# Kernel tuning notes

Hardware: AMD Instinct MI355X
Metric: run time of the kernel (lower is better)

Reference implementation:

```python
import math
import jax
import jax.numpy as jnp
from jax import lax
import numpy as np

D_MODEL = 1024
BATCH = 8
SEQ = 8192
DEPTH = 4

CTX_LEN = 256
GRID_W = 64
ROPE_BASE = 10000.0
NORM_EPS = 1e-6

MLA_HEADS = 6
MLA_NOPE = 64
MLA_ROPE = 32
MLA_QK = MLA_NOPE + MLA_ROPE
MLA_V = 64
MLA_Q_RANK = 384
MLA_KV_RANK = 256
DENSE_BLOCK = 128

S5_GROUPS = 16
S5_GROUP_CH = 16
S5_CH = S5_GROUPS * S5_GROUP_CH
S5_STATE = 64

SWA_HEADS = 6
SWA_KV_HEADS = 2
SWA_HEAD_DIM = 64
SWA_WINDOW = 128
SWA_BLOCK = 128

MIX_W = MLA_HEADS * MLA_V + S5_CH + SWA_HEADS * SWA_HEAD_DIM
IN_SPLITS = (MLA_Q_RANK, MLA_KV_RANK, MLA_ROPE, S5_CH,
             SWA_HEADS * SWA_HEAD_DIM, SWA_KV_HEADS * SWA_HEAD_DIM, SWA_KV_HEADS * SWA_HEAD_DIM)
IN_W = sum(IN_SPLITS)
IN_OFFSETS = tuple(int(o) for o in np.cumsum(IN_SPLITS)[:-1])

D_FF = 2816


F32 = jnp.float32


def rms_norm(x, g):
    xf = x.astype(F32)
    y = xf * lax.rsqrt(jnp.mean(xf * xf, axis=-1, keepdims=True) + NORM_EPS)
    return (y * g.astype(F32)).astype(x.dtype)


def axial_rope_tables(rows, cols, rot_dim):
    n_freq = rot_dim // 4
    inv = ROPE_BASE ** (-jnp.arange(n_freq, dtype=F32) / n_freq)
    ang = jnp.concatenate([rows.astype(F32)[:, None] * inv[None, :],
                           cols.astype(F32)[:, None] * inv[None, :]], axis=-1)
    return jnp.cos(ang), jnp.sin(ang)


def apply_rope(x, tables):
    cos, sin = tables
    cos = cos[None, :, None, :].astype(x.dtype)
    sin = sin[None, :, None, :].astype(x.dtype)
    x1, x2 = jnp.split(x, 2, axis=-1)
    return jnp.concatenate([x1 * cos - x2 * sin, x1 * sin + x2 * cos], axis=-1)


def mla_queries(c_q, g_lora, w_uq, g_qk, rope):
    b, t, _ = c_q.shape
    q = (rms_norm(c_q, g_lora) @ w_uq).reshape(b, t, MLA_HEADS, MLA_QK)
    q = rms_norm(q, g_qk)
    if rope is not None:
        q = jnp.concatenate([q[..., :MLA_NOPE], apply_rope(q[..., MLA_NOPE:], rope)], axis=-1)
    return q


def mla_keys_values(c_kv, k_rope, g_lora, w_ukv, g_qk, rope):
    b, t, _ = c_kv.shape
    kv = (rms_norm(c_kv, g_lora) @ w_ukv).reshape(b, t, MLA_HEADS, MLA_NOPE + MLA_V)
    k_nope, v = kv[..., :MLA_NOPE], kv[..., MLA_NOPE:]
    k_r = jnp.broadcast_to(k_rope[:, :, None, :], (b, t, MLA_HEADS, MLA_ROPE))
    k = rms_norm(jnp.concatenate([k_nope, k_r], axis=-1), g_qk)
    if rope is not None:
        k = jnp.concatenate([k[..., :MLA_NOPE], apply_rope(k[..., MLA_NOPE:], rope)], axis=-1)
    return k, v


def mla_latent_attention(q, k_lat, v_lat, k_ctx, v_ctx):
    b, t, h, _ = q.shape
    keys = jnp.concatenate([k_lat, k_ctx], axis=1)
    vals = jnp.concatenate([v_lat, v_ctx], axis=1)
    n_blk = t // DENSE_BLOCK
    q_blocks = jnp.moveaxis(q.reshape(b, n_blk, DENSE_BLOCK, h, MLA_QK), 1, 0)

    def one_block(qb):
        s = jnp.einsum('bqhd,bkhd->bhqk', qb, keys).astype(F32) * (MLA_QK ** -0.5)
        p = jax.nn.softmax(s, axis=-1).astype(vals.dtype)
        return jnp.einsum('bhqk,bkhd->bqhd', p, vals)

    out = lax.map(one_block, q_blocks)
    return jnp.moveaxis(out, 0, 1).reshape(b, t, h * MLA_V)


def mla_context_attention(q, k, v):
    b, t, h, _ = q.shape
    s = jnp.einsum('bqhd,bkhd->bhqk', q, k).astype(F32) * (MLA_QK ** -0.5)
    p = jax.nn.softmax(s, axis=-1).astype(v.dtype)
    return jnp.einsum('bhqk,bkhd->bqhd', p, v).reshape(b, t, h * MLA_V)


def s5_discretize(a_re, a_im, log_dt, b_re, b_im):
    lam = lax.complex(a_re.astype(F32), a_im.astype(F32))
    dt = jnp.exp(log_dt.astype(F32))[:, None]
    a_bar = jnp.exp(lam * dt)
    b_mat = lax.complex(b_re.astype(F32), b_im.astype(F32))
    b_bar = ((a_bar - 1.0) / lam)[:, :, None] * b_mat
    return a_bar, b_bar


def _linear_recurrence_combine(e1, e2):
    a1, b1 = e1
    a2, b2 = e2
    return a1 * a2, a2[:, None] * b1 + b2


def s5_scan(u, a_bar, b_bar, h0, reverse):
    bu = jnp.einsum('btgh,gph->tbgp', u.astype(jnp.complex64), b_bar)
    if h0 is not None:
        bu = bu.at[-1 if reverse else 0].add(a_bar * h0)
    a = jnp.broadcast_to(a_bar, (bu.shape[0],) + a_bar.shape)
    _, h = lax.associative_scan(_linear_recurrence_combine, (a, bu), reverse=reverse, axis=0)
    return h


def s5_readout(h, c_mat):
    return jnp.real(jnp.einsum('tbgp,ghp->btgh', h, c_mat))


def s5_bidirectional(u_lat, u_ctx, a_re, a_im, log_dt, b_re, b_im, c_re, c_im, d_skip, w_glu, b_glu,
                     need_ctx):
    b, t, _ = u_lat.shape
    n_ctx = u_ctx.shape[1]
    ul = u_lat.astype(F32)
    uc = u_ctx.astype(F32)
    ul_g = ul.reshape(b, t, S5_GROUPS, S5_GROUP_CH)
    uc_g = uc.reshape(b, n_ctx, S5_GROUPS, S5_GROUP_CH)
    d32 = d_skip.astype(F32)
    y_lat = d32 * ul
    y_ctx = d32 * uc if need_ctx else None
    for direction in range(2):
        reverse = direction == 1
        a_bar, b_bar = s5_discretize(a_re[direction], a_im[direction], log_dt[direction],
                                     b_re[direction], b_im[direction])
        c_mat = lax.complex(c_re[direction].astype(F32), c_im[direction].astype(F32))
        h_ctx = s5_scan(uc_g, a_bar, b_bar, None, reverse)
        h0 = h_ctx[0] if reverse else h_ctx[-1]
        h_lat = s5_scan(ul_g, a_bar, b_bar, h0, reverse)
        y_lat = y_lat + s5_readout(h_lat, c_mat).reshape(b, t, S5_CH)
        if need_ctx:
            y_ctx = y_ctx + s5_readout(h_ctx, c_mat).reshape(b, n_ctx, S5_CH)

    def half_glu(y):
        z = jax.nn.gelu(y)
        return z * jax.nn.sigmoid(z @ w_glu.astype(F32) + b_glu.astype(F32))

    out_lat = half_glu(y_lat).astype(u_lat.dtype)
    out_ctx = half_glu(y_ctx).astype(u_ctx.dtype) if need_ctx else None
    return out_lat, out_ctx


def swa_queries(q_raw, g_qk, rope):
    b, t, _ = q_raw.shape
    q = rms_norm(q_raw.reshape(b, t, SWA_HEADS, SWA_HEAD_DIM), g_qk)
    return apply_rope(q, rope) if rope is not None else q


def swa_keys_values(k_raw, v_raw, g_qk, rope):
    b, t, _ = k_raw.shape
    k = rms_norm(k_raw.reshape(b, t, SWA_KV_HEADS, SWA_HEAD_DIM), g_qk)
    if rope is not None:
        k = apply_rope(k, rope)
    return k, v_raw.reshape(b, t, SWA_KV_HEADS, SWA_HEAD_DIM)


def swa_latent_attention(q, k, v, k_ctx, v_ctx, sink):
    b, t, h, d = q.shape
    blk = SWA_BLOCK
    n_blk = t // blk
    rep = h // SWA_KV_HEADS
    n_ctx = k_ctx.shape[1]
    qb = q.reshape(b, n_blk, blk, SWA_KV_HEADS, rep, d)

    def band(z):
        zp = jnp.pad(z, ((0, 0), (blk, blk), (0, 0), (0, 0))).reshape(b, n_blk + 2, blk, SWA_KV_HEADS, d)
        return jnp.concatenate([zp[:, :-2], zp[:, 1:-1], zp[:, 2:]], axis=2)

    kb, vb = band(k), band(v)
    q_pos = jnp.arange(n_blk)[:, None] * blk + jnp.arange(blk)[None, :]
    k_pos = jnp.arange(n_blk)[:, None] * blk - blk + jnp.arange(3 * blk)[None, :]
    rel = k_pos[:, None, :] - q_pos[:, :, None]
    valid = (jnp.abs(rel) <= SWA_WINDOW) & (k_pos[:, None, :] >= 0) & (k_pos[:, None, :] < t)
    scale = d ** -0.5
    s_band = jnp.einsum('bnqgrd,bnkgd->bngrqk', qb, kb).astype(F32) * scale
    s_band = jnp.where(valid[None, :, None, None], s_band, -jnp.inf)
    s_ctx = jnp.einsum('bnqgrd,blgd->bngrql', qb, k_ctx).astype(F32) * scale
    s_sink = jnp.broadcast_to(sink.astype(F32).reshape(SWA_KV_HEADS, rep)[None, None, :, :, None, None],
                              s_ctx.shape[:-1] + (1,))
    p = jax.nn.softmax(jnp.concatenate([s_sink, s_ctx, s_band], axis=-1), axis=-1).astype(v.dtype)
    out = (jnp.einsum('bngrql,blgd->bnqgrd', p[..., 1:1 + n_ctx], v_ctx)
           + jnp.einsum('bngrqk,bnkgd->bnqgrd', p[..., 1 + n_ctx:], vb))
    return out.reshape(b, t, h * d)


def swa_context_attention(q, k, v, sink):
    b, t, h, d = q.shape
    rep = h // SWA_KV_HEADS
    qg = q.reshape(b, t, SWA_KV_HEADS, rep, d)
    s = jnp.einsum('bqgrd,bkgd->bgrqk', qg, k).astype(F32) * (d ** -0.5)
    s_sink = jnp.broadcast_to(sink.astype(F32).reshape(SWA_KV_HEADS, rep)[None, :, :, None, None],
                              s.shape[:-1] + (1,))
    p = jax.nn.softmax(jnp.concatenate([s_sink, s], axis=-1), axis=-1)[..., 1:].astype(v.dtype)
    return jnp.einsum('bgrqk,bkgd->bqgrd', p, v).reshape(b, t, h * d)


def conv_ffn(h, w_up, conv_w, conv_b, w_down):
    u = h @ w_up
    up = jnp.pad(u, ((0, 0), (1, 1), (0, 0)))
    u = up[:, :-2] * conv_w[0] + up[:, 1:-1] * conv_w[1] + up[:, 2:] * conv_w[2] + conv_b
    a, g = jnp.split(u, 2, axis=-1)
    return (jax.nn.silu(g) * a) @ w_down


def setup_inputs(seed: int = 0) -> dict:
    key = jax.random.key(seed)
    keys = iter(jax.random.split(key, 48))

    def nrm(shape, scale):
        return scale * jax.random.normal(next(keys), shape, F32)

    L, D = DEPTH, D_MODEL
    G, P, Hg = S5_GROUPS, S5_STATE, S5_GROUP_CH
    state_idx = jnp.arange(P, dtype=F32)
    return {
        'x': nrm((BATCH, SEQ, D), 1.0),
        'c': nrm((BATCH, D), 1.0),
        'ctx': nrm((BATCH, CTX_LEN, D), 1.0),
        'c_ctx': nrm((D,), 1.0),
        'w_mod': nrm((L, D, 6 * D), 0.5 * D ** -0.5),
        'b_mod': nrm((L, 6 * D), 0.01),
        'norm1': 1.0 + nrm((L, D), 0.1),
        'w_in': nrm((L, D, IN_W), D ** -0.5),
        'mla_q_lora_g': 1.0 + nrm((L, MLA_Q_RANK), 0.1),
        'mla_w_uq': nrm((L, MLA_Q_RANK, MLA_HEADS * MLA_QK), MLA_Q_RANK ** -0.5),
        'mla_kv_lora_g': 1.0 + nrm((L, MLA_KV_RANK), 0.1),
        'mla_w_ukv': nrm((L, MLA_KV_RANK, MLA_HEADS * (MLA_NOPE + MLA_V)), MLA_KV_RANK ** -0.5),
        'mla_q_norm': 1.0 + nrm((L, MLA_QK), 0.1),
        'mla_k_norm': 1.0 + nrm((L, MLA_QK), 0.1),
        's5_a_re': -0.5 + nrm((L, 2, G, P), 0.01),
        's5_a_im': math.pi * state_idx + nrm((L, 2, G, P), 0.01),
        's5_log_dt': jax.random.uniform(next(keys), (L, 2, G), F32, math.log(1e-3), math.log(1e-1)),
# ... rest of the reference not shown
```

## Files before the change

### kernel.hip

```cpp
#include <hip/hip_runtime.h>
#include <hip/hip_cooperative_groups.h>
#include <cstdio>
#include <cstdint>
namespace cg = cooperative_groups;

typedef unsigned short u16;
typedef short bf16x8 __attribute__((ext_vector_type(8)));
typedef short s16x4 __attribute__((ext_vector_type(4)));
typedef float f32x16 __attribute__((ext_vector_type(16)));
typedef float f32x4 __attribute__((ext_vector_type(4)));
typedef float f32x2 __attribute__((ext_vector_type(2)));
typedef unsigned u32x4 __attribute__((ext_vector_type(4)));
typedef unsigned u32x2 __attribute__((ext_vector_type(2)));
typedef __bf16 bf16x2_t __attribute__((ext_vector_type(2)));
#define DI __device__ __forceinline__
#define LAS __attribute__((address_space(3)))

constexpr int DM = 1024, NBATCH = 8, TLAT = 8192, NLAYER = 4, TCTX = 256;
constexpr int MLAT = NBATCH * TLAT, MCTX = NBATCH * TCTX, MTOT = MLAT + MCTX;
constexpr int PROJ_LD = 928, DFF = 2816;
constexpr float EPS = 1e-6f, LOG2E = 1.4426950408889634f;
constexpr int NTHREADS = 512;
constexpr int PITCH = 144;
constexpr int LDS_SCR = 2048;
// ... 3 lines not shown
constexpr size_t al256(size_t x) { return (x + 255) / 256 * 256; }
constexpr size_t OFF_CTXX = 0;
constexpr size_t OFF_MOD = OFF_CTXX + (size_t)MCTX * DM * 4;
constexpr size_t OFF_ROPE = OFF_MOD + al256((size_t)NLAYER * 9 * 6144 * 4);
constexpr size_t ROPE_COSA = 0, ROPE_SINA = (size_t)TLAT * 16 * 4, ROPE_COSS = 2 * ROPE_SINA, ROPE_SINS = ROPE_COSS + (size_t)TLAT * 32 * 4;
constexpr size_t OFF_S5PW = OFF_ROPE + 2 * (size_t)TLAT * 16 * 4 + 2 * (size_t)TLAT * 32 * 4;
constexpr size_t OFF_S5Q = OFF_S5PW + (size_t)NLAYER * 2 * 16 * 64 * 65 * 16;
constexpr size_t OFF_W = OFF_S5Q + (size_t)NLAYER * 2 * 16 * 64 * 16;
constexpr size_t W_IN = 0, W_OUT = W_IN + (size_t)1664 * 1024, W_UP = W_OUT + (size_t)1024 * 1024, W_DN = W_UP + (size_t)5632 * 1024,
                 W_UQ = W_DN + (size_t)1024 * 2816, W_UKV = W_UQ + (size_t)576 * 384, W_GLU = W_UKV + (size_t)768 * 256, W_LAYER = W_GLU + (size_t)256 * 256;
constexpr size_t OFF_S5T = OFF_W + (size_t)NLAYER * W_LAYER * 2;
constexpr size_t S5_KC = 0, S5_BST = S5_KC + (size_t)16 * 127 * 256, S5_MRD = S5_BST + (size_t)16 * 256 * 1024, S5_LAYER = S5_MRD + (size_t)16 * 1024 * 256;
constexpr size_t OFF_H = OFF_S5T + (size_t)NLAYER * S5_LAYER * 2;
constexpr size_t OFF_MIX = OFF_H + (size_t)MTOT * 1024 * 2;
constexpr size_t OFF_SST = OFF_MIX + (size_t)MTOT * 1024 * 2;
constexpr size_t OFF_HIN = OFF_SST + (size_t)1056 * 16 * 256 * 4;
constexpr size_t OFF_ZB = OFF_HIN + (size_t)1056 * 16 * 256 * 2;
constexpr size_t OFF_BIG = OFF_ZB + (size_t)MTOT * 256 * 2;
constexpr size_t OFF_PROJ = OFF_BIG;
constexpr size_t OFF_QM = OFF_PROJ + (size_t)MTOT * PROJ_LD * 2;
constexpr size_t OFF_KM = OFF_QM + (size_t)MTOT * 576 * 2;
constexpr size_t OFF_VM = OFF_KM + (size_t)MTOT * 576 * 2;
constexpr size_t OFF_QS = OFF_VM + (size_t)MTOT * 384 * 2;
constexpr size_t OFF_KS = OFF_QS + (size_t)MTOT * 384 * 2;
constexpr size_t OFF_VS = OFF_KS + (size_t)MTOT * 128 * 2;
constexpr size_t OFF_END1 = OFF_VS + (size_t)MTOT * 128 * 2;
constexpr size_t OFF_ACT = OFF_BIG;
constexpr size_t OFF_END2 = OFF_ACT + (size_t)MTOT * DFF * 2;
constexpr size_t OFF_ZERO = OFF_END1 > OFF_END2 ? OFF_END1 : OFF_END2;
constexpr size_t OFF_BAR = OFF_ZERO + 8192;
constexpr size_t WS_NEED = OFF_BAR + 16384;

struct P {
  const float *x, *c, *ctx, *c_ctx, *w_mod, *b_mod, *norm1, *w_in, *q_lora_g, *w_uq, *kv_lora_g, *w_ukv, *q_norm, *k_norm, *a_re, *a_im, *log_dt, *b_re, *b_im, *c_re,
      *c_im, *s5_d, *w_glu, *b_glu, *sq_norm, *sk_norm, *sink, *w_out, *norm2, *w_up, *conv_w, *conv_b, *w_down;
  float* out;
  char* ws;
};

DI unsigned pk2(float a, float b) { f32x2 v = {a, b}; bf16x2_t r = __builtin_convertvector(v, bf16x2_t); return __builtin_bit_cast(unsigned, r); }
DI float bflo(unsigned w) { return __uint_as_float(w << 16); }
DI float bfhi(unsigned w) { return __uint_as_float(w & 0xffff0000u); }
DI int otid() { int t = threadIdx.x; asm volatile("" : "+v"(t)); return t; }
DI int crow(int r, int hi) { return (r & 3) + 8 * (r >> 2) + 4 * hi; }
DI f32x16 mfma(bf16x8 a, bf16x8 b, f32x16 c) { return __builtin_amdgcn_mfma_f32_32x32x16_bf16(a, b, c, 0, 0, 0); }
DI float ex2(float x) { return __builtin_amdgcn_exp2f(x); }
DI float rcpf_(float x) { return __builtin_amdgcn_rcpf(x); }
DI float xsum32(float v) { auto rr = __builtin_amdgcn_permlane32_swap(__float_as_uint(v), __float_as_uint(v), false, false); return __uint_as_float(rr[0]) + __uint_as_float(rr[1]); }
DI float xmax32(float v) { auto rr = __builtin_amdgcn_permlane32_swap(__float_as_uint(v), __float_as_uint(v), false, false); return fmaxf(__uint_as_float(rr[0]), __uint_as_float(rr[1])); }
DI void st4(u16* p, float a, float b, float c, float d) { u32x2 w = {pk2(a, b), pk2(c, d)}; *(u32x2*)p = w; }
DI float silu_f(float g) { return g * rcpf_(1.f + ex2(-g * LOG2E)); }
DI float sigmoid_f(float g) { return rcpf_(1.f + ex2(-g * LOG2E)); }
DI float gelu_tanh(float x) { const float u = 0.7978845608028654f * (x + 0.044715f * x * x * x); const float th = 1.f - 2.f * rcpf_(1.f + ex2(2.f * LOG2E * u)); return 0.5f * x * (1.f + th); }
DI float* xrow(const P& p, int m) { return m < MLAT ? p.out + (size_t)m * DM : (float*)(p.ws + OFF_CTXX) + (size_t)(m - MLAT) * DM; }
DI int modidx(int m) { return m < MLAT ? (m >> 13) : 8; }
DI const float* modv(const P& p, int l, int mi) { return (const float*)(p.ws + OFF_MOD) + ((size_t)l * 9 + mi) * 6144; }
DI size_t head_row(int m, int h, int H) {
  if (m < MLAT) return ((size_t)((m >> 13) * H + h) << 13) + (m & 8191);
  const int r = m - MLAT; return (size_t)NBATCH * H * TLAT + (size_t)((r >> 8) * H + h) * TCTX + (r & 255);
}
DI u16* wl(const P& p, int l) { return (u16*)(p.ws + OFF_W) + (size_t)l * W_LAYER; }
DI u16* s5t(const P& p, int l) { return (u16*)(p.ws + OFF_S5T) + (size_t)l * S5_LAYER; }
DI int s5_tokbase(int row) { return row < 1024 ? (row >> 7) * TLAT + (row & 127) * 64 : MLAT + ((row - 1024) >> 2) * TCTX + ((row - 1024) & 3) * 64; }

DI int tile_steps(int MT, int NT, int RM, int RN) {
  if (gridDim.x == 256) { const int SM = (MT + RM - 1) / RM, SN = (NT + RN - 1) / RN; return (SM * SN + 7) >> 3; }
  return (MT * NT + gridDim.x - 1) / gridDim.x;
}
DI bool tile_get(int s, int MT, int NT, int RM, int RN, int& mt, int& nt) {
  if (gridDim.x == 256) {
    const int xcd = blockIdx.x & 7, slot = blockIdx.x >> 3; const int SM = (MT + RM - 1) / RM, SN = (NT + RN - 1) / RN;
    const int st = s * 8 + xcd; if (st >= SM * SN) return false;
    mt = (st / SN) * RM + slot % RM; nt = (st % SN) * RN + slot / RM;
    return mt < MT && nt < NT;
  }
  const int it = s * gridDim.x + blockIdx.x; if (it >= MT * NT) return false;
  mt = it / NT; nt = it % NT; return true;
}

struct LdRows {
  const u16* p[4];
  DI u32x4 load(int j, int kc) const { return *(const u32x4*)(p[j] + (size_t)kc * 8); }
};
struct LdS5A {
  const u16* pu[4]; const u16* ph[4];
  DI u32x4 load(int j, int kc) const {
    const u16* q = kc < 128 ? pu[j] + (size_t)(kc >> 1) * PROJ_LD + (kc & 1) * 8 : ph[j] + (kc - 128) * 8;
    return *(const u32x4*)q;
  }
};
struct LdS5B {
  const u16* pk[2]; const u16* pm[2];
  DI u32x4 load(int j, int kc) const {
    const u16* q = kc < 128 ? pk[j] - (kc >> 1) * 256 + (kc & 1) * 8 : pm[j] + (kc - 128) * 8;
    return *(const u32x4*)q;
  }
};

template <int NA, int NB, class AL, class BL>
DI void gemm_issue(int tid, const AL& al, const BL& bl, int nk, u32x4 (&ra0)[NA], u32x4 (&rb0)[NB], u32x4 (&ra1)[NA], u32x4 (&rb1)[NB]) {
  const int lc = tid & 7, k1 = nk > 1 ? 1 : 0;
#pragma unroll
  for (int j = 0; j < NA; ++j) ra0[j] = al.load(j, lc);
#pragma unroll
  for (int j = 0; j < NB; ++j) rb0[j] = bl.load(j, lc);
#pragma unroll
// ... 101 lines not shown
  {
    const int n = tid >> 3, kc = tid & 7, nd = ntile * 64 + n;
    if (nd < Nd) {
      const float* t = tile + (kc * 8) * 65 + n;
      u32x4 w = {pk2(t[0], t[65]), pk2(t[130], t[195]), pk2(t[260], t[325]), pk2(t[390], t[455])};
      *(u32x4*)(dst + (size_t)nd * K + kt * 64 + kc * 8) = w;
    }
  }
}

static __device__ __forceinline__ void mod_item(const P& p, int it, char* lds) {
  const int l = it / 96, n0 = (it % 96) * 64, tid = threadIdx.x;
  float* sv = (float*)lds;
  float* red = sv + 9 * 1024;
  __syncthreads();
  for (int i = tid; i < 9 * 1024; i += NTHREADS) { const int j = i >> 10, k = i & 1023; const float v = j < 8 ? p.c[j * 1024 + k] : p.c_ctx[k]; sv[i] = v / (1.f + expf(-v)); }
  __syncthreads();
  const int c = tid & 63, kg = tid >> 6;
  float acc[9];
#pragma unroll
  for (int j = 0; j < 9; ++j) acc[j] = 0.f;
  const float* w = p.w_mod + ((size_t)l * 1024 + kg * 128) * 6144 + n0 + c;
  for (int kk = 0; kk < 128; ++kk) {
    const float wv = w[(size_t)kk * 6144];
#pragma unroll
    for (int j = 0; j < 9; ++j) acc[j] += sv[j * 1024 + kg * 128 + kk] * wv;
  }
#pragma unroll
  for (int j = 0; j < 9; ++j) red[(kg * 9 + j) * 64 + c] = acc[j];
  __syncthreads();
  for (int q = tid; q < 576; q += NTHREADS) {
    const int j = q >> 6, cc = q & 63; float s = 0.f;
#pragma unroll
    for (int g = 0; g < 8; ++g) s += red[(g * 9 + j) * 64 + cc];
    ((float*)(p.ws + OFF_MOD))[((size_t)l * 9 + j) * 6144 + n0 + cc] = s + p.b_mod[l * 6144 + n0 + cc];
  }
}

static __device__ __forceinline__ void phase0(const P& p, char* lds) {
  constexpr int NMOD = 384, TPL = 2886;
  for (int it = blockIdx.x; it < NMOD + NLAYER * TPL; it += gridDim.x) {
    if (it < NMOD) { mod_item(p, it, lds); continue; }
    const int u = it - NMOD, l = u / TPL, r = u % TPL;
    u16* W = wl(p, l);
    if (r < 400) transpose_tile(p.w_in + (size_t)l * 1024 * 1568, 1568, 1024, 1568, 1, nullptr, W + W_IN, r / 25, r % 25, lds);
    else if (r < 656) { const int q = r - 400; transpose_tile(p.w_out + (size_t)l * 1024 * 1024, 1024, 1024, 1024, 0, nullptr, W + W_OUT, q / 16, q % 16, lds); }
    else if (r < 2064) { const int q = r - 656; transpose_tile(p.w_up + (size_t)l * 1024 * 5632, 5632, 1024, 5632, 2, nullptr, W + W_UP, q / 88, q % 88, lds); }
    else if (r < 2768) { const int q = r - 2064; transpose_tile(p.w_down + (size_t)l * 2816 * 1024, 1024, 2816, 1024, 0, nullptr, W + W_DN, q / 16, q % 16, lds); }
    else if (r < 2822) { const int q = r - 2768; transpose_tile(p.w_uq + (size_t)l * 384 * 576, 576, 384, 576, 0, p.q_lora_g + l * 384, W + W_UQ, q / 9, q % 9, lds); }
    else if (r < 2870) { const int q = r - 2822; transpose_tile(p.w_ukv + (size_t)l * 256 * 768, 768, 256, 768, 0, p.kv_lora_g + l * 256, W + W_UKV, q / 12, q % 12, lds); }
    else { const int q = r - 2870; transpose_tile(p.w_glu + (size_t)l * 256 * 256, 256, 256, 256, 0, nullptr, W + W_GLU, q / 4, q % 4, lds); }
  }
  const size_t gt = (size_t)blockIdx.x * NTHREADS + threadIdx.x, gn = (size_t)gridDim.x * NTHREADS;
  for (size_t i = gt; i < (size_t)MLAT * DM / 4; i += gn) ((f32x4*)p.out)[i] = ((const f32x4*)p.x)[i];
  for (size_t i = gt; i < (size_t)MCTX * DM / 4; i += gn) ((f32x4*)(p.ws + OFF_CTXX))[i] = ((const f32x4*)p.ctx)[i];
  for (size_t i = gt; i < (size_t)TLAT * 48; i += gn) {
    const int t = (int)(i / 48), j = (int)(i % 48);
    const int row = t >> 6, col = t & 63;
    int pos; double ex; float* cd; float* sd;
    if (j < 16) { const int f = j & 7; pos = j < 8 ? row : col; ex = -(double)f / 8.0; cd = (float*)(p.ws + OFF_ROPE + ROPE_COSA) + t * 16 + j; sd = (float*)(p.ws + OFF_ROPE + ROPE_SINA) + t * 16 + j; }
    else { const int jj = j - 16, f = jj & 15; pos = jj < 16 ? row : col; ex = -(double)f / 16.0; cd = (float*)(p.ws + OFF_ROPE + ROPE_COSS) + t * 32 + jj; sd = (float*)(p.ws + OFF_ROPE + ROPE_SINS) + t * 32 + jj; }
    const float inv = (float)exp(ex * 9.210340371976184);
    const float ang = (float)pos * inv;
    double s, c; sincos((double)ang, &s, &c);
    *cd = (float)c; *sd = (float)s;
  }
  const dc* PW = (const dc*)(p.ws + OFF_S5PW); const dc* QQ = (const dc*)(p.ws + OFF_S5Q);
  for (size_t i = gt; i < (size_t)NLAYER * 16 * 127 * 16; i += gn) {
    const int ii = (int)(i & 15); const int rest = (int)(i >> 4); const int dd = rest % 127, lg = rest / 127, g = lg & 15, l = lg >> 4;
    const int d = dd - 63;
    double acc[16];
#pragma unroll
    for (int o = 0; o < 16; ++o) acc[o] = 0.0;
    for (int dir = 0; dir < 2; ++dir) {
      if ((dir == 0 && d < 0) || (dir == 1 && d > 0)) continue;
      const int base = ((l * 2 + dir) * 16 + g) * 64; const int ad = d < 0 ? -d : d;
      const float* cr = p.c_re + (size_t)((l * 2 + dir) * 16 + g) * 16 * 64; const float* ci_ = p.c_im + (size_t)((l * 2 + dir) * 16 + g) * 16 * 64;
      for (int pp = 0; pp < 64; ++pp) {
        const dc a = PW[(size_t)(base + pp) * 65 + ad], q = QQ[base + pp];
        const size_t bi = (size_t)(base + pp) * 16 + ii; const dc B = {(double)p.b_re[bi], (double)p.b_im[bi]};
        const dc t1 = cmul(cmul(a, q), B);
#pragma unroll
        for (int o = 0; o < 16; ++o) acc[o] += (double)cr[o * 64 + pp] * t1.re - (double)ci_[o * 64 + pp] * t1.im;
      }
    }
    if (d == 0) acc[ii] += (double)p.s5_d[l * 256 + g * 16 + ii];
    u16* dst = s5t(p, l) + S5_KC + (size_t)(g * 127 + dd) * 256 + ii;
#pragma unroll
    for (int o = 0; o < 16; ++o) dst[o * 16] = (u16)(pk2((float)acc[o], 0.f) & 0xffff);
  }
  for (size_t i = gt; i < (size_t)NLAYER * 16 * 256 * 1024; i += gn) {
    const int k = (int)(i & 1023), n = (int)((i >> 10) & 255), g = (int)((i >> 18) & 15), l = (int)(i >> 22);
    const int dir = n >> 7, pp = (n >> 1) & 63, reim = n & 1, s = k >> 4, ii = k & 15;
    const int base = ((l * 2 + dir) * 16 + g) * 64 + pp; const int e = dir == 0 ? 63 - s : s;
    const size_t bi = (size_t)base * 16 + ii; const dc B = {(double)p.b_re[bi], (double)p.b_im[bi]};
    const dc v = cmul(cmul(PW[(size_t)base * 65 + e], QQ[base]), B);
    (s5t(p, l) + S5_BST)[((size_t)g * 256 + n) * 1024 + k] = (u16)(pk2((float)(reim ? v.im : v.re), 0.f) & 0xffff);
  }
  for (size_t i = gt; i < (size_t)NLAYER * 16 * 1024 * 256; i += gn) {
    const int k = (int)(i & 255), n = (int)((i >> 8) & 1023), g = (int)((i >> 18) & 15), l = (int)(i >> 22);
    const int dir = k >> 7, pp = (k >> 1) & 63, reim = k & 1, t = n >> 4, o = n & 15;
    const int base = ((l * 2 + dir) * 16 + g) * 64 + pp; const int e = dir == 0 ? t + 1 : 64 - t;
    const size_t ci = ((size_t)(((l * 2 + dir) * 16 + g) * 16 + o)) * 64 + pp; const dc C = {(double)p.c_re[ci], (double)p.c_im[ci]};
    const dc v = cmul(C, PW[(size_t)base * 65 + e]);
    (s5t(p, l) + S5_MRD)[((size_t)g * 1024 + n) * 256 + k] = (u16)(pk2((float)(reim ? -v.im : v.re), 0.f) & 0xffff);
  }
}

static __device__ __forceinline__ void phase_norm(const P& p, int l, int which) {
  const int tid = otid(), lane = tid & 63, wid = tid >> 6;
  const float* gw = (which ? p.norm2 : p.norm1) + l * 1024;
  u16* H = (u16*)(p.ws + OFF_H);
  const int mend = (which == 1 && l == NLAYER - 1) ? MLAT : MTOT;
  for (int m = blockIdx.x * 8 + wid; m < mend; m += gridDim.x * 8) {
    const float* xr = xrow(p, m);
    const float* mv = modv(p, l, modidx(m)) + which * 3072;
    f32x4 v[4]; float ss = 0.f;
#pragma unroll
    for (int j = 0; j < 4; ++j) { v[j] = *(const f32x4*)(xr + j * 256 + lane * 4); ss += v[j][0] * v[j][0] + v[j][1] * v[j][1] + v[j][2] * v[j][2] + v[j][3] * v[j][3]; }
#pragma unroll
    for (int o = 32; o > 0; o >>= 1) ss += __shfl_xor(ss, o);
    const float rs = rsqrtf(ss * (1.f / 1024.f) + EPS);
    f32x4 gq[4], shq[4], scq[4];
#pragma unroll
    for (int j = 0; j < 4; ++j) { const int c = j * 256 + lane * 4; gq[j] = *(const f32x4*)(gw + c); shq[j] = *(const f32x4*)(mv + c); scq[j] = *(const f32x4*)(mv + 1024 + c); }
#pragma unroll
    for (int j = 0; j < 4; ++j) {
      const int c = j * 256 + lane * 4;
      float o[4];
#pragma unroll
      for (int e = 0; e < 4; ++e) o[e] = v[j][e] * rs * gq[j][e] * (1.f + scq[j][e]) + shq[j][e];
      st4(H + (size_t)m * 1024 + c, o[0], o[1], o[2], o[3]);
    }
  }
}

static __device__ __forceinline__ void phase_inproj(const P& p, int l, char* lds) {
  const int tid = otid(), lane = tid & 63, wid = tid >> 6, r32 = lane & 31, hi = lane >> 5, wm = wid >> 1, wn = wid & 1, lr = tid >> 3;
  const u16* H = (const u16*)(p.ws + OFF_H); const u16* W = wl(p, l) + W_IN;
  u16* proj = (u16*)(p.ws + OFF_PROJ);
  const float* cosS = (const float*)(p.ws + OFF_ROPE + ROPE_COSS); const float* sinS = (const float*)(p.ws + OFF_ROPE + ROPE_SINS);
  const int ns = tile_steps(264, 12, 16, 2);
  u32x4 ra0[4], rb0[2], ra1[4], rb1[2];
  LdRows al, bl; int mt, nt;
  auto mk = [&](int mt_, int nt_, LdRows& a_, LdRows& b_) {
#pragma unroll
    for (int j = 0; j < 4; ++j) a_.p[j] = H + (size_t)(mt_ * 256 + lr + 64 * j) * 1024;
#pragma unroll
    for (int j = 0; j < 2; ++j) b_.p[j] = W + (size_t)(nt_ * 128 + lr + 64 * j) * 1024;
    b_.p[2] = b_.p[3] = b_.p[0];
  };
  int s = tile_next(0, ns, 264, 12, 16, 2, mt, nt);
  if (s >= 0) { mk(mt, nt, al, bl); gemm_issue<4, 2>(tid, al, bl, 16, ra0, rb0, ra1, rb1); }
  while (s >= 0) {
    f32x16 acc[2][2]; zero_acc(acc);
    __syncthreads();
    gemm_run<4, 2, 2, 2>(tid, lds + LDS_SCR, al, bl, 16, acc, ra0, rb0, ra1, rb1);
    int mt2 = 0, nt2 = 0; const int s2 = tile_next(s + 1, ns, 264, 12, 16, 2, mt2, nt2);
    if (s2 >= 0) { mk(mt2, nt2, al, bl); gemm_issue<4, 2>(tid, al, bl, 16, ra0, rb0, ra1, rb1); }
    const int n0w = nt * 128 + wn * 64, mw = mt * 256 + wm * 64;
    if (n0w < 896) {
#pragma unroll
      for (int tm = 0; tm < 2; ++tm) {
        const int m = mw + 32 * tm + r32;
        u16* dst = proj + (size_t)m * PROJ_LD + n0w;
#pragma unroll
        for (int tn = 0; tn < 2; ++tn) {
#pragma unroll
          for (int rg = 0; rg < 4; ++rg) st4(dst + 32 * tn + 8 * rg + 4 * hi, acc[tm][tn][4 * rg], acc[tm][tn][4 * rg + 1], acc[tm][tn][4 * rg + 2], acc[tm][tn][4 * rg + 3]);
        }
      }
    } else if (n0w < 1408) {
      const bool isq = n0w < 1280; const int head = isq ? (n0w - 896) >> 6 : (n0w - 1280) >> 6;
      const float* g = (isq ? p.sq_norm : p.sk_norm) + l * 64;
      u16* dbase = (u16*)(p.ws + (isq ? OFF_QS : OFF_KS));
      const float osc = isq ? 0.125f * LOG2E : 1.f;
#pragma unroll
      for (int tm = 0; tm < 2; ++tm) {
        const int m = mw + 32 * tm + r32;
        float ss = 0.f;
#pragma unroll
        for (int r = 0; r < 16; ++r) ss += acc[tm][0][r] * acc[tm][0][r] + acc[tm][1][r] * acc[tm][1][r];
        ss = xsum32(ss);
        const float rs = rsqrtf(ss * (1.f / 64.f) + EPS);
        u16* dst = dbase + head_row(m, head, isq ? 6 : 2) * 64;
// ... 453 lines not shown
  if (live(0)) qk(0, pA0, pA1);
  int s_cur = 0, s_nxt = 1, s_wr = 2;
#pragma unroll 1
  for (int i = 0; i < NT; i += 2) {
    step(pA0, pA1, pB0, pB1, i, s_cur, s_nxt, s_wr);
    if (i + 1 >= NT) break;
    step(pB0, pB1, pA0, pA1, i + 1, s_nxt, s_wr, s_cur);
    const int t_ = s_cur; s_cur = s_wr; s_wr = s_nxt; s_nxt = t_;
  }
  const float inv = rcpf_(xsum32(lrun));
  u16* orow = Op + (size_t)(wid * 32 + r32) * 1024;
#pragma unroll
  for (int rg = 0; rg < 4; ++rg) {
    st4(orow + 8 * rg + 4 * hi, o0[4 * rg] * inv, o0[4 * rg + 1] * inv, o0[4 * rg + 2] * inv, o0[4 * rg + 3] * inv);
    st4(orow + 32 + 8 * rg + 4 * hi, o1[4 * rg] * inv, o1[4 * rg + 1] * inv, o1[4 * rg + 2] * inv, o1[4 * rg + 3] * inv);
  }
}

static __device__ __forceinline__ void phase_attn(const P& p, int l, char* lds) {
  if (blockIdx.x < 32) s5_scan_item(p, l, blockIdx.x);
  const int tid = otid();
  const u16* Qm = (const u16*)(p.ws + OFF_QM); const u16* Km = (const u16*)(p.ws + OFF_KM); const u16* Vm = (const u16*)(p.ws + OFF_VM);
  const u16* Qs = (const u16*)(p.ws + OFF_QS); const u16* Ks = (const u16*)(p.ws + OFF_KS); const u16* Vs = (const u16*)(p.ws + OFF_VS);
  u16* mix = (u16*)(p.ws + OFF_MIX);
  constexpr size_t CTX6 = (size_t)NBATCH * 6 * TLAT, CTX2 = (size_t)NBATCH * 2 * TLAT;
  const int nunits = l == NLAYER - 1 ? 3072 : 3168;
  for (int it = blockIdx.x; it < nunits; it += gridDim.x) {
    __syncthreads();
    if (it < 3072) {
      const int u = it < 1536 ? it : it - 1536;
      const int rr = u >> 8, bb = u & 255, bh = rr * 8 + (bb & 7), qb = bb >> 3, b = bh / 6, h = bh % 6, q0 = qb * 256;
      if (it < 1536) {
        const size_t r0 = (size_t)bh * TLAT, c0 = CTX6 + (size_t)bh * TCTX;
        attn_unit<96>(tid, lds, Qm + (r0 + q0) * 96, Km + r0 * 96, Vm + r0 * 64, 128, 0, Km + c0 * 96, Vm + c0 * 64, 4, q0, false, 0.f, 0.f, mix + (size_t)(b * TLAT + q0) * 1024 + h * 64);
      } else {
        const int kvh = h / 3, lo = q0 - 128 < 0 ? 0 : q0 - 128, hi_ = q0 + 384 > TLAT ? TLAT : q0 + 384;
        const size_t r0 = (size_t)(b * 2 + kvh) * TLAT, c0 = CTX2 + (size_t)(b * 2 + kvh) * TCTX;
        attn_unit<64>(tid, lds, Qs + ((size_t)bh * TLAT + q0) * 64, Ks + (r0 + lo) * 64, Vs + (r0 + lo) * 64, (hi_ - lo) >> 6, lo, Ks + c0 * 64, Vs + c0 * 64, 4, q0, true, p.sink[l * 6 + h] * LOG2E, 1.f,
                      mix + (size_t)(b * TLAT + q0) * 1024 + 640 + h * 64);
      }
    } else {
      const int u = it - 3072, ty = u / 48, bh = u % 48, b = bh / 6, h = bh % 6;
      if (ty == 0) {
        const size_t c0 = CTX6 + (size_t)bh * TCTX;
        attn_unit<96>(tid, lds, Qm + c0 * 96, Km + c0 * 96, Vm + c0 * 64, 4, 0, Km, Vm, 0, 0, false, 0.f, 0.f, mix + (size_t)(MLAT + b * TCTX) * 1024 + h * 64);
      } else {
        const int kvh = h / 3; const size_t c0 = CTX2 + (size_t)(b * 2 + kvh) * TCTX;
        attn_unit<64>(tid, lds, Qs + (CTX6 + (size_t)bh * TCTX) * 64, Ks + c0 * 64, Vs + c0 * 64, 4, 0, Ks, Vs, 0, 0, false, p.sink[l * 6 + h] * LOG2E, 1.f, mix + (size_t)(MLAT + b * TCTX) * 1024 + 640 + h * 64);
      }
    }
  }
}

static __device__ __forceinline__ void phase_resid_gemm(const P& p, int l, const u16* A, const u16* W, int ldk, int gate_off, char* lds) {
  const int tid = otid(), lane = tid & 63, wid = tid >> 6, r32 = lane & 31, hi = lane >> 5, wm = wid >> 1, wn = wid & 1, lr = tid >> 3;
  const int MT = l == NLAYER - 1 ? 256 : 264;
  const int ns = tile_steps(MT, 8, 4, 8), nk = ldk >> 6;
  u32x4 ra0[4], rb0[2], ra1[4], rb1[2];
  LdRows al, bl; int mt, nt;
  auto mk = [&](int mt_, int nt_, LdRows& a_, LdRows& b_) {
#pragma unroll
    for (int j = 0; j < 4; ++j) a_.p[j] = A + (size_t)(mt_ * 256 + lr + 64 * j) * ldk;
#pragma unroll
    for (int j = 0; j < 2; ++j) b_.p[j] = W + (size_t)(nt_ * 128 + lr + 64 * j) * ldk;
    b_.p[2] = b_.p[3] = b_.p[0];
  };
  int s = tile_next(0, ns, MT, 8, 4, 8, mt, nt);
  if (s >= 0) { mk(mt, nt, al, bl); gemm_issue<4, 2>(tid, al, bl, nk, ra0, rb0, ra1, rb1); }
  while (s >= 0) {
    f32x16 acc[2][2]; zero_acc(acc);
    __syncthreads();
    gemm_run<4, 2, 2, 2, true>(tid, lds + LDS_SCR, al, bl, nk, acc, ra0, rb0, ra1, rb1);
    int mt2 = 0, nt2 = 0; const int s2 = tile_next(s + 1, ns, MT, 8, 4, 8, mt2, nt2);
    if (s2 >= 0) { mk(mt2, nt2, al, bl); gemm_issue<4, 2>(tid, al, bl, nk, ra0, rb0, ra1, rb1); }
    float* xb = xrow(p, mt * 256); const float* gv = modv(p, l, modidx(mt * 256)) + gate_off;
#pragma unroll
    for (int tn = 0; tn < 2; ++tn) {
      const int n = nt * 128 + wn * 64 + 32 * tn + r32; const float g = gv[n];
      float* xp = xb + (size_t)(wm * 64 + 4 * hi) * DM + n;
      float xv[2][16];
#pragma unroll
      for (int tm = 0; tm < 2; ++tm)
#pragma unroll
        for (int r = 0; r < 16; ++r) xv[tm][r] = xp[(size_t)(32 * tm + (r & 3) + 8 * (r >> 2)) * DM];
#pragma unroll
      for (int tm = 0; tm < 2; ++tm)
#pragma unroll
        for (int r = 0; r < 16; ++r) xp[(size_t)(32 * tm + (r & 3) + 8 * (r >> 2)) * DM] = xv[tm][r] + g * acc[tm][tn][r];
    }
    s = s2; mt = mt2; nt = nt2;
  }
}

static __device__ __forceinline__ void phase_ffn_up(const P& p, int l, char* lds) {
  const int tid = otid(), lane = tid & 63, wid = tid >> 6, r32 = lane & 31, hi = lane >> 5, wm = wid >> 1, wn = wid & 1, lr = tid >> 3;
  const u16* H = (const u16*)(p.ws + OFF_H); const u16* W = wl(p, l) + W_UP; u16* act = (u16*)(p.ws + OFF_ACT);
  const float* cw = p.conv_w + (size_t)l * 3 * 5632; const float* cb = p.conv_b + (size_t)l * 5632;
  char* tile = lds + LDS_SCR;
  const int MEND = l == NLAYER - 1 ? MLAT : MTOT;
  const int RT = (MEND + 253) / 254;
  const int ns = tile_steps(RT, 44, 8, 4);
  u32x4 ra0[4], rb0[2], ra1[4], rb1[2];
  LdRows al, bl; int rt, nt;
  auto mk = [&](int rt_, int nt_, LdRows& a_, LdRows& b_) {
    const int ts_ = 254 * rt_ - 1;
#pragma unroll
    for (int j = 0; j < 4; ++j) { const int tt = ts_ + lr + 64 * j; a_.p[j] = (tt >= 0 && tt < MTOT) ? H + (size_t)tt * 1024 : (const u16*)(p.ws + OFF_ZERO); }
#pragma unroll
    for (int j = 0; j < 2; ++j) b_.p[j] = W + (size_t)(nt_ * 128 + lr + 64 * j) * 1024;
    b_.p[2] = b_.p[3] = b_.p[0];
  };
  int s = tile_next(0, ns, RT, 44, 8, 4, rt, nt);
  if (s >= 0) { mk(rt, nt, al, bl); gemm_issue<4, 2>(tid, al, bl, 16, ra0, rb0, ra1, rb1); }
  while (s >= 0) {
    const int tstart = 254 * rt - 1;
    f32x16 acc[2][2]; zero_acc(acc);
    __syncthreads();
    gemm_run<4, 2, 2, 2>(tid, lds + LDS_SCR, al, bl, 16, acc, ra0, rb0, ra1, rb1);
    int rt2 = 0, nt2 = 0; const int s2 = tile_next(s + 1, ns, RT, 44, 8, 4, rt2, nt2);
    if (s2 >= 0) { mk(rt2, nt2, al, bl); gemm_issue<4, 2>(tid, al, bl, 16, ra0, rb0, ra1, rb1); }
#pragma unroll
    for (int tm = 0; tm < 2; ++tm) {
      char* trow = tile + (wm * 64 + 32 * tm + r32) * 528;
#pragma unroll
      for (int tn = 0; tn < 2; ++tn)
#pragma unroll
        for (int rg = 0; rg < 4; ++rg) { f32x4 v = {acc[tm][tn][4 * rg], acc[tm][tn][4 * rg + 1], acc[tm][tn][4 * rg + 2], acc[tm][tn][4 * rg + 3]}; *(f32x4*)(trow + (wn * 64 + 32 * tn + 8 * rg + 4 * hi) * 4) = v; }
    }
    __syncthreads();
    {
      const int cgp = tid & 7, wn2 = cgp >> 2, j0 = (cgp & 3) * 8;
      const int ca0 = nt * 64 + wn2 * 32 + j0;
      const int lca = (wn2 * 64 + j0) * 4, lcg = lca + 128;
      float wa0[8], wa1[8], wa2[8], ba[8], wg0[8], wg1[8], wg2[8], bg[8];
#pragma unroll
      for (int e = 0; e < 8; ++e) {
        wa0[e] = cw[ca0 + e]; wa1[e] = cw[5632 + ca0 + e]; wa2[e] = cw[2 * 5632 + ca0 + e]; ba[e] = cb[ca0 + e];
// ... 64 lines not shown
  asm volatile("s_waitcnt vmcnt(0)" ::: "memory");
  __syncthreads();
  if (threadIdx.x == 0) {
    unsigned* bar = b.bar;
    __builtin_amdgcn_s_waitcnt(0);
    unsigned nloc = b.st[0], nx = b.st[1];
    if (nloc == 0u) { xcd_barrier_complete(bar, b.x, nloc, nx); b.st[0] = nloc; b.st[1] = nx; }
    const unsigned old = xb_add(&bar[XB_XSUB(b.x)], 1u);
    const unsigned gen = old / nloc;
    if (old + 1u == (gen + 1u) * nloc) {
      __builtin_amdgcn_fence(__ATOMIC_RELEASE, "agent");
      asm volatile("s_waitcnt vmcnt(0)" ::: "memory");
      const unsigned og = xb_add(&bar[XB_TOP], 1u);
      const unsigned tg = og / nx;
      if (og + 1u == (tg + 1u) * nx) xb_add(&bar[XB_TOPGEN], 1u);
      else XB_SPIN(xb_ld(&bar[XB_TOPGEN]) == tg, bar);
      __builtin_amdgcn_fence(__ATOMIC_ACQUIRE, "agent");
      xb_add(&bar[XB_XGEN(b.x)], 1u);
      asm volatile("s_waitcnt vmcnt(0)" ::: "memory");
    } else {
      XB_SPIN(xb_ld(&bar[XB_XGEN(b.x)]) == gen, bar);
      __builtin_amdgcn_fence(__ATOMIC_ACQUIRE, "agent");
      asm volatile("s_waitcnt vmcnt(0)" ::: "memory");
    }
  }
  __syncthreads();
}

__global__ void __launch_bounds__(NTHREADS) fwd_kernel(P p) {
  extern __shared__ __attribute__((aligned(16))) char lds_raw[];
  char* lds = lds_raw + LDS_FRONT;
  cg::grid_group grid = cg::this_grid();
  if (threadIdx.x == 0) *(u32x4*)lds_raw = u32x4{0u, 0u, 0u, 0u};
  __syncthreads();
  const XcdBarrier xb = xcd_barrier_post((unsigned*)(p.ws + OFF_BAR), (volatile LAS unsigned*)lds_raw);
  phase_pre(p);
  grid.sync();
  phase0(p, lds);
  xcd_barrier(xb);
  for (int l = 0; l < NLAYER; ++l) {
    phase_norm(p, l, 0);
    xcd_barrier(xb);
    phase_inproj(p, l, lds);
    xcd_barrier(xb);
    phase_mla_prep(p, l, lds);
    phase_s5_states(p, l, lds);
    xcd_barrier(xb);
    phase_attn(p, l, lds);
    xcd_barrier(xb);
    phase_s5_out(p, l, lds);
    xcd_barrier(xb);
    phase_glu(p, l, lds);
    xcd_barrier(xb);
    phase_resid_gemm(p, l, (const u16*)(p.ws + OFF_MIX), wl(p, l) + W_OUT, 1024, 2048, lds);
    xcd_barrier(xb);
    phase_norm(p, l, 1);
    xcd_barrier(xb);
    phase_ffn_up(p, l, lds);
    xcd_barrier(xb);
    phase_resid_gemm(p, l, (const u16*)(p.ws + OFF_ACT), wl(p, l) + W_DN, DFF, 5120, lds);
    xcd_barrier(xb);
  }
}

extern "C" void kernel_launch(void* const* d_in, const int* in_sizes, int n_in, void* d_out, int out_size, void* d_ws, size_t ws_size, hipStream_t stream) {
  static int grid_blocks = 0;
  if (!grid_blocks) {
    if (ws_size < WS_NEED) { fprintf(stderr, "kernel_launch: workspace too small: %zu < %zu\n", ws_size, (size_t)WS_NEED); return; }
    if (hipFuncSetAttribute((const void*)fwd_kernel, hipFuncAttributeMaxDynamicSharedMemorySize, LDS_TOTAL) != hipSuccess) { fprintf(stderr, "kernel_launch: LDS attribute failed\n"); return; }
    int dev = 0, cus = 0, per_cu = 0;
    hipGetDevice(&dev);
    hipDeviceGetAttribute(&cus, hipDeviceAttributeMultiprocessorCount, dev);
    hipOccupancyMaxActiveBlocksPerMultiprocessor(&per_cu, fwd_kernel, NTHREADS, LDS_TOTAL);
    if (per_cu < 1) { fprintf(stderr, "kernel_launch: occupancy 0\n"); return; }
    grid_blocks = cus;
  }
  P p{};
  const float** fp = (const float**)&p;
  for (int i = 0; i < 33; ++i) fp[i] = (const float*)d_in[i];
  p.out = (float*)d_out; p.ws = (char*)d_ws;
  (void)hipMemsetAsync((char*)d_ws + OFF_BAR, 0, XCD_BAR_WORDS * 4, stream);
  void* args[] = {&p};
  hipError_t e = hipLaunchCooperativeKernel((void*)fwd_kernel, dim3(grid_blocks), dim3(NTHREADS), args, LDS_TOTAL, stream);
  if (e != hipSuccess) fprintf(stderr, "cooperative launch failed: %s (grid %d)\n", hipGetErrorString(e), grid_blocks);
}
```

Baseline: 17.77 ms.

## Drop initial residual copy and read inputs directly; process two rows per warp in norm

Removes the phase0 copy of x and ctx into the output/ctx-residual buffers. The first norm reads the inputs directly, and the first residual GEMM reads x from the input while writing the residual to the output buffer. The goal is to avoid a full 256MB read plus write at startup. The norm phase also processes two rows per warp and hoists the gain vector, adding memory-level parallelism at the cost of more registers.

```diff
diff --git a/kernel.hip b/kernel.hip
--- a/kernel.hip
+++ b/kernel.hip
@@ -79,6 +79,7 @@
 DI float silu_f(float g) { return g * rcpf_(1.f + ex2(-g * LOG2E)); }
 DI float sigmoid_f(float g) { return rcpf_(1.f + ex2(-g * LOG2E)); }
 DI float gelu_tanh(float x) { const float u = 0.7978845608028654f * (x + 0.044715f * x * x * x); const float th = 1.f - 2.f * rcpf_(1.f + ex2(2.f * LOG2E * u)); return 0.5f * x * (1.f + th); }
+DI const float* xin(const P& p, int m) { return m < MLAT ? p.x + (size_t)m * DM : p.ctx + (size_t)(m - MLAT) * DM; }
 DI float* xrow(const P& p, int m) { return m < MLAT ? p.out + (size_t)m * DM : (float*)(p.ws + OFF_CTXX) + (size_t)(m - MLAT) * DM; }
 DI int modidx(int m) { return m < MLAT ? (m >> 13) : 8; }
 DI const float* modv(const P& p, int l, int mi) { return (const float*)(p.ws + OFF_MOD) + ((size_t)l * 9 + mi) * 6144; }
@@ -286,8 +287,6 @@
     else { const int q = r - 2870; transpose_tile(p.w_glu + (size_t)l * 256 * 256, 256, 256, 256, 0, nullptr, W + W_GLU, q / 4, q % 4, lds); }
   }
   const size_t gt = (size_t)blockIdx.x * NTHREADS + threadIdx.x, gn = (size_t)gridDim.x * NTHREADS;
-  for (size_t i = gt; i < (size_t)MLAT * DM / 4; i += gn) ((f32x4*)p.out)[i] = ((const f32x4*)p.x)[i];
-  for (size_t i = gt; i < (size_t)MCTX * DM / 4; i += gn) ((f32x4*)(p.ws + OFF_CTXX))[i] = ((const f32x4*)p.ctx)[i];
   for (size_t i = gt; i < (size_t)TLAT * 48; i += gn) {
     const int t = (int)(i / 48), j = (int)(i % 48);
     const int row = t >> 6, col = t & 63;
@@ -346,25 +345,44 @@
   const float* gw = (which ? p.norm2 : p.norm1) + l * 1024;
   u16* H = (u16*)(p.ws + OFF_H);
   const int mend = (which == 1 && l == NLAYER - 1) ? MLAT : MTOT;
-  for (int m = blockIdx.x * 8 + wid; m < mend; m += gridDim.x * 8) {
-    const float* xr = xrow(p, m);
-    const float* mv = modv(p, l, modidx(m)) + which * 3072;
-    f32x4 v[4]; float ss = 0.f;
-#pragma unroll
-    for (int j = 0; j < 4; ++j) { v[j] = *(const f32x4*)(xr + j * 256 + lane * 4); ss += v[j][0] * v[j][0] + v[j][1] * v[j][1] + v[j][2] * v[j][2] + v[j][3] * v[j][3]; }
-#pragma unroll
-    for (int o = 32; o > 0; o >>= 1) ss += __shfl_xor(ss, o);
-    const float rs = rsqrtf(ss * (1.f / 1024.f) + EPS);
-    f32x4 gq[4], shq[4], scq[4];
-#pragma unroll
-    for (int j = 0; j < 4; ++j) { const int c = j * 256 + lane * 4; gq[j] = *(const f32x4*)(gw + c); shq[j] = *(const f32x4*)(mv + c); scq[j] = *(const f32x4*)(mv + 1024 + c); }
+  const bool first = l == 0 && which == 0;
+  f32x4 gq[4];
+#pragma unroll
+  for (int j = 0; j < 4; ++j) gq[j] = *(const f32x4*)(gw + j * 256 + lane * 4);
+  for (int m0 = blockIdx.x * 8 + wid; m0 < mend; m0 += gridDim.x * 16) {
+    const int m1 = m0 + gridDim.x * 8; const bool has1 = m1 < mend; const int m1c = has1 ? m1 : m0;
+    const float* xr0 = first ? xin(p, m0) : xrow(p, m0); const float* xr1 = first ? xin(p, m1c) : xrow(p, m1c);
+    const float* mv0 = modv(p, l, modidx(m0)) + which * 3072; const float* mv1 = modv(p, l, modidx(m1c)) + which * 3072;
+    f32x4 v0[4], v1[4], sh0[4], sc0[4], sh1[4], sc1[4];
+#pragma unroll
+    for (int j = 0; j < 4; ++j) { v0[j] = *(const f32x4*)(xr0 + j * 256 + lane * 4); v1[j] = *(const f32x4*)(xr1 + j * 256 + lane * 4); }
+#pragma unroll
+    for (int j = 0; j < 4; ++j) { const int c = j * 256 + lane * 4; sh0[j] = *(const f32x4*)(mv0 + c); sc0[j] = *(const f32x4*)(mv0 + 1024 + c); sh1[j] = *(const f32x4*)(mv1 + c); sc1[j] = *(const f32x4*)(mv1 + 1024 + c); }
+    float s0 = 0.f, s1 = 0.f;
+#pragma unroll
+    for (int j = 0; j < 4; ++j)
+#pragma unroll
+      for (int e = 0; e < 4; ++e) { s0 += v0[j][e] * v0[j][e]; s1 += v1[j][e] * v1[j][e]; }
+#pragma unroll
+    for (int o = 32; o > 0; o >>= 1) { s0 += __shfl_xor(s0, o); s1 += __shfl_xor(s1, o); }
+    const float r0 = rsqrtf(s0 * (1.f / 1024.f) + EPS), r1 = rsqrtf(s1 * (1.f / 1024.f) + EPS);
 #pragma unroll
     for (int j = 0; j < 4; ++j) {
       const int c = j * 256 + lane * 4;
       float o[4];
 #pragma unroll
-      for (int e = 0; e < 4; ++e) o[e] = v[j][e] * rs * gq[j][e] * (1.f + scq[j][e]) + shq[j][e];
-      st4(H + (size_t)m * 1024 + c, o[0], o[1], o[2], o[3]);
+      for (int e = 0; e < 4; ++e) o[e] = v0[j][e] * r0 * gq[j][e] * (1.f + sc0[j][e]) + sh0[j][e];
+      st4(H + (size_t)m0 * 1024 + c, o[0], o[1], o[2], o[3]);
+    }
+    if (has1) {
+#pragma unroll
+      for (int j = 0; j < 4; ++j) {
+        const int c = j * 256 + lane * 4;
+        float o[4];
+#pragma unroll
+        for (int e = 0; e < 4; ++e) o[e] = v1[j][e] * r1 * gq[j][e] * (1.f + sc1[j][e]) + sh1[j][e];
+        st4(H + (size_t)m1 * 1024 + c, o[0], o[1], o[2], o[3]);
+      }
     }
   }
 }
@@ -924,7 +942,7 @@
   }
 }
 
-static __device__ __forceinline__ void phase_resid_gemm(const P& p, int l, const u16* A, const u16* W, int ldk, int gate_off, char* lds) {
+static __device__ __forceinline__ void phase_resid_gemm(const P& p, int l, const u16* A, const u16* W, int ldk, int gate_off, char* lds, bool from_input = false) {
   const int tid = otid(), lane = tid & 63, wid = tid >> 6, r32 = lane & 31, hi = lane >> 5, wm = wid >> 1, wn = wid & 1, lr = tid >> 3;
   const int MT = l == NLAYER - 1 ? 256 : 264;
   const int ns = tile_steps(MT, 8, 4, 8), nk = ldk >> 6;
@@ -950,11 +968,12 @@
     for (int tn = 0; tn < 2; ++tn) {
       const int n = nt * 128 + wn * 64 + 32 * tn + r32; const float g = gv[n];
       float* xp = xb + (size_t)(wm * 64 + 4 * hi) * DM + n;
+      const float* xs = (from_input ? xin(p, mt * 256) : (const float*)xb) + (size_t)(wm * 64 + 4 * hi) * DM + n;
       float xv[2][16];
 #pragma unroll
       for (int tm = 0; tm < 2; ++tm)
 #pragma unroll
-        for (int r = 0; r < 16; ++r) xv[tm][r] = xp[(size_t)(32 * tm + (r & 3) + 8 * (r >> 2)) * DM];
+        for (int r = 0; r < 16; ++r) xv[tm][r] = xs[(size_t)(32 * tm + (r & 3) + 8 * (r >> 2)) * DM];
 #pragma unroll
       for (int tm = 0; tm < 2; ++tm)
 #pragma unroll
@@ -1125,7 +1144,7 @@
     xcd_barrier(xb);
     phase_glu(p, l, lds);
     xcd_barrier(xb);
-    phase_resid_gemm(p, l, (const u16*)(p.ws + OFF_MIX), wl(p, l) + W_OUT, 1024, 2048, lds);
+    phase_resid_gemm(p, l, (const u16*)(p.ws + OFF_MIX), wl(p, l) + W_OUT, 1024, 2048, lds, l == 0);
     xcd_barrier(xb);
     phase_norm(p, l, 1);
     xcd_barrier(xb);
```

Measured after the change: 17.64 ms. About the same (-0.8%).
